# Optimization experiments

Hardware: AMD Instinct MI355X
Metric: run time of the kernel (lower is better)

Reference implementation:

```python
"""Hybrid interleaved decoder trunk: 4 post-norm (DeepNorm) layers alternating RWKV-7 time mixing (layers 0, 2) and causal differential attention with a shared T5 relative-position bias (layers 1, 3). Every layer is followed by a gated MLP with a causal depthwise conv (width 3) on the gate branch.
Input  x: (BATCH, SEQ, D_MODEL) float32.
Output   : (BATCH, SEQ, D_MODEL) float32.
"""
import math
import jax, jax.numpy as jnp
from jax import lax

D_MODEL = 2048
BATCH = 2
SEQ = 8192
DEPTH = 4

N_MIXERS = 2
N_RWKV = (DEPTH + 1) // 2
N_DIFF = DEPTH // 2
RWKV_HEAD = 64
RWKV_HEADS = D_MODEL // RWKV_HEAD
LORA_DECAY = 96
LORA_AAA = 96
LORA_MV = 64
LORA_GATE = 128
GN_EPS = 64e-5
DIFF_QK = 128
DIFF_V = 256
DIFF_HEADS = D_MODEL // DIFF_V
Q_BLOCK = 128
REL_BUCKETS = 32
REL_MAX_EXACT = 16
REL_MAX_DIST = 128
D_FF = ((8 * D_MODEL // 3 + 127) // 128) * 128
CONV_W = 3
LN_EPS = 1e-5
ALPHA = (2 * DEPTH) ** 0.25
BETA = (8 * DEPTH) ** -0.25


def layer_norm(x, g, b):
    xf = x.astype(jnp.float32)
    mu = xf.mean(-1, keepdims=True)
    var = jnp.square(xf - mu).mean(-1, keepdims=True)
    return ((xf - mu) * lax.rsqrt(var + LN_EPS) * g + b).astype(x.dtype)


def token_shift(x):
    return jnp.pad(x, ((0, 0), (1, 0), (0, 0)))[:, :-1]


def wkv7_scan(r, decay, k, v, a_vec, b_vec):
    """RWKV-7 state recurrence. All inputs (B, T, H, N). State S: (B, H, N_v, N_k).
    S_t = S_{t-1} (diag(w_t) + a_t^T b_t) + v_t^T k_t ;  y_t = S_t r_t."""
    B, T, H, N = r.shape

    def step(S, inp):
        r_t, w_t, k_t, v_t, a_t, b_t = inp
        sa = jnp.einsum('bhij,bhj->bhi', S, a_t)
        S = S * w_t[:, :, None, :] + sa[..., None] * b_t[:, :, None, :] + v_t[..., None] * k_t[:, :, None, :]
        y = jnp.einsum('bhij,bhj->bhi', S, r_t)
        return S, y

    xs = tuple(jnp.moveaxis(t.astype(jnp.float32), 1, 0) for t in (r, decay, k, v, a_vec, b_vec))
    S0 = jnp.zeros((B, H, N, N), jnp.float32)
    _, y = lax.scan(step, S0, xs)
    return jnp.moveaxis(y, 0, 1)


def rwkv7_mix(x, v_first, vres, mu, w_rkv, w0, w1, w2, a0, a1, a2, g1, g2, k_k, k_a, r_k, lnx_g, lnx_b, w_o):
    B, T, D = x.shape
    H, N = RWKV_HEADS, RWKV_HEAD
    xx = token_shift(x) - x
    xr, xw, xk, xv, xa, xg = (x + xx * mu[i] for i in range(6))
    r = xr @ w_rkv[0]
    k = xk @ w_rkv[1]
    v = xv @ w_rkv[2]
    w = -jax.nn.softplus(-(w0 + jnp.tanh(xw @ w1) @ w2)) - 0.5
    if vres is None:
        v_first = v
    else:
        v0, v1, v2 = vres
        v = v + (v_first - v) * jax.nn.sigmoid(v0 + (xv @ v1) @ v2)
    a = jax.nn.sigmoid(a0 + (xa @ a1) @ a2)
    g = jax.nn.sigmoid(xg @ g1) @ g2
    kk = (k * k_k).reshape(B, T, H, N).astype(jnp.float32)
    kk = kk / jnp.maximum(jnp.sqrt(jnp.sum(kk * kk, -1, keepdims=True)), 1e-12)
    k = k * (1 + (a - 1) * k_a)
    r_h = r.reshape(B, T, H, N)
    k_h = k.reshape(B, T, H, N)
    v_h = v.reshape(B, T, H, N)
    a_h = a.reshape(B, T, H, N).astype(jnp.float32)
    decay = jnp.exp(-jnp.exp(w.astype(jnp.float32))).reshape(B, T, H, N)
    y = wkv7_scan(r_h, decay, k_h, v_h, -kk, kk * a_h)
    mean = y.mean(-1, keepdims=True)
    var = jnp.square(y - mean).mean(-1, keepdims=True)
    y = ((y - mean) * lax.rsqrt(var + GN_EPS)).reshape(B, T, D) * lnx_g + lnx_b
    bonus = jnp.sum(r_h * k_h * r_k, -1, keepdims=True) * v_h
    y = (y + bonus.reshape(B, T, D)).astype(x.dtype)
    return (y * g) @ w_o, v_first


def rel_bucket(dist):
    n = jnp.maximum(dist, 0)
    large = REL_MAX_EXACT + (jnp.log(jnp.maximum(n, 1).astype(jnp.float32) / REL_MAX_EXACT)
                             / math.log(REL_MAX_DIST / REL_MAX_EXACT)
                             * (REL_BUCKETS - REL_MAX_EXACT)).astype(jnp.int32)
    large = jnp.minimum(large, REL_BUCKETS - 1)
    return jnp.where(n < REL_MAX_EXACT, n, large)


def diff_attn_mix(x, w_qkv, lam, subln_g, w_o, rel_bias, lambda_init):
    B, T, D = x.shape
    H = DIFF_HEADS
    q, k, v = jnp.split(x @ w_qkv, 3, axis=-1)
    q = q.reshape(B, T, H, 2, DIFF_QK) * (DIFF_QK ** -0.5)
    k = k.reshape(B, T, H, 2, DIFF_QK)
    v = v.reshape(B, T, H, DIFF_V)
    lamf = lam.astype(jnp.float32)
    lam_full = jnp.exp(jnp.sum(lamf[0] * lamf[1])) - jnp.exp(jnp.sum(lamf[2] * lamf[3])) + lambda_init
    k_pos = jnp.arange(T)
    n_blk = T // Q_BLOCK

    def block(i):
        start = i * Q_BLOCK
        q_blk = lax.dynamic_slice_in_dim(q, start, Q_BLOCK, axis=1)
        s = jnp.einsum('bqhcd,bkhcd->bhcqk', q_blk, k).astype(jnp.float32)
        dist = (start + jnp.arange(Q_BLOCK))[:, None] - k_pos[None, :]
        bias = jnp.transpose(rel_bias[rel_bucket(dist)], (2, 0, 1))
        s = s + bias[None, :, None].astype(jnp.float32)
        s = jnp.where(dist >= 0, s, -1e30)
        p = jax.nn.softmax(s, axis=-1)
        attn = p[:, :, 0] - lam_full * p[:, :, 1]
        return jnp.einsum('bhqk,bkhd->bqhd', attn.astype(v.dtype), v)

    o = lax.map(block, jnp.arange(n_blk))
    o = jnp.moveaxis(o, 0, 1).reshape(B, T, H, DIFF_V).astype(jnp.float32)
    o = o * lax.rsqrt(jnp.mean(o * o, -1, keepdims=True) + LN_EPS) * subln_g * (1.0 - lambda_init)
    return o.reshape(B, T, D).astype(x.dtype) @ w_o


def conv_glu(x, w_up, conv_w, conv_b, w_down):
    T = x.shape[1]
    u, g = jnp.split(x @ w_up, 2, axis=-1)
    gp = jnp.pad(g, ((0, 0), (CONV_W - 1, 0), (0, 0)))
    gc = conv_b
    for j in range(CONV_W):
        gc = gc + gp[:, j:j + T] * conv_w[j]
    return (u * jax.nn.gelu(gc)) @ w_down


def setup_inputs(seed: int = 0) -> dict:
    key = jax.random.key(seed)
    ks = iter(jax.random.split(key, 40))
    nrm = lambda shape, s: jax.random.normal(next(ks), shape, jnp.float32) * s
    D, H, N, F = D_MODEL, RWKV_HEADS, RWKV_HEAD, D_FF
    nv = max(N_RWKV - 1, 1)
    ramp = (jnp.arange(D, dtype=jnp.float32) / (D - 1)) ** 0.85
    return {
        "x": nrm((BATCH, SEQ, D), 1.0),
        "ln_g": 1.0 + nrm((DEPTH, 2, D), 0.05),
        "ln_b": nrm((DEPTH, 2, D), 0.02),
        "rw_mu": jax.random.uniform(next(ks), (N_RWKV, 6, D), jnp.float32),
        "rw_w_rkv": nrm((N_RWKV, 3, D, D), D ** -0.5),
        "rw_w0": -6.0 + 5.0 * ramp[None] + nrm((N_RWKV, D), 0.1),
        "rw_w1": nrm((N_RWKV, D, LORA_DECAY), D ** -0.5),
        "rw_w2": nrm((N_RWKV, LORA_DECAY, D), 0.1 * LORA_DECAY ** -0.5),
        "rw_a0": nrm((N_RWKV, D), 0.1),
        "rw_a1": nrm((N_RWKV, D, LORA_AAA), D ** -0.5),
        "rw_a2": nrm((N_RWKV, LORA_AAA, D), 0.3 * LORA_AAA ** -0.5),
        "rw_v0": nrm((nv, D), 0.1),
        "rw_v1": nrm((nv, D, LORA_MV), D ** -0.5),
        "rw_v2": nrm((nv, LORA_MV, D), 0.3 * LORA_MV ** -0.5),
        "rw_g1": nrm((N_RWKV, D, LORA_GATE), D ** -0.5),
        "rw_g2": nrm((N_RWKV, LORA_GATE, D), LORA_GATE ** -0.5),
        "rw_k_k": 0.85 + nrm((N_RWKV, D), 0.05),
        "rw_k_a": 1.0 + nrm((N_RWKV, D), 0.05),
        "rw_r_k": nrm((N_RWKV, H, N), 0.1),
        "rw_lnx_g": 1.0 + nrm((N_RWKV, D), 0.05),
        "rw_lnx_b": nrm((N_RWKV, D), 0.02),
        "rw_w_o": nrm((N_RWKV, D, D), BETA * D ** -0.5),
        "da_w_qkv": nrm((N_DIFF, D, 3 * D), D ** -0.5),
        "da_lam": nrm((N_DIFF, 4, DIFF_QK), 0.1),
        "da_subln_g": 1.0 + nrm((N_DIFF, DIFF_V), 0.05),
        "da_w_o": nrm((N_DIFF, D, D), BETA * D ** -0.5),
        "rel_bias": nrm((REL_BUCKETS, DIFF_HEADS), 0.5),
        "ff_w_up": nrm((DEPTH, D, 2 * F), D ** -0.5),
        "ff_conv_w": nrm((DEPTH, CONV_W, F), CONV_W ** -0.5),
        "ff_conv_b": nrm((DEPTH, F), 0.02),
        "ff_w_down": nrm((DEPTH, F, D), BETA * F ** -0.5),
    }


def reference(x, ln_g, ln_b, rw_mu, rw_w_rkv, rw_w0, rw_w1, rw_w2, rw_a0, rw_a1, rw_a2,
              rw_v0, rw_v1, rw_v2, rw_g1, rw_g2, rw_k_k, rw_k_a, rw_r_k, rw_lnx_g, rw_lnx_b, rw_w_o,
              da_w_qkv, da_lam, da_subln_g, da_w_o, rel_bias,
              ff_w_up, ff_conv_w, ff_conv_b, ff_w_down):
    v_first = None
    for i in range(DEPTH):
        j = i // N_MIXERS
        if i % N_MIXERS == 0:
            vres = None if j == 0 else (rw_v0[j - 1], rw_v1[j - 1], rw_v2[j - 1])
            h, v_first = rwkv7_mix(x, v_first, vres, rw_mu[j], rw_w_rkv[j], rw_w0[j], rw_w1[j], rw_w2[j],
                                   rw_a0[j], rw_a1[j], rw_a2[j], rw_g1[j], rw_g2[j], rw_k_k[j], rw_k_a[j],
                                   rw_r_k[j], rw_lnx_g[j], rw_lnx_b[j], rw_w_o[j])
        else:
            lambda_init = 0.8 - 0.6 * math.exp(-0.3 * i)
            h = diff_attn_mix(x, da_w_qkv[j], da_lam[j], da_subln_g[j], da_w_o[j], rel_bias, lambda_init)
        x = layer_norm(ALPHA * x + h, ln_g[i, 0], ln_b[i, 0])
        x = layer_norm(ALPHA * x + conv_glu(x, ff_w_up[i], ff_conv_w[i], ff_conv_b[i], ff_w_down[i]),
                       ln_g[i, 1], ln_b[i, 1])
    return x
```

## Files before the change

kernel.hip:

```cpp
#include <hip/hip_runtime.h>
#include <hip/hip_cooperative_groups.h>
#include <cstdio>
namespace cg = cooperative_groups;

#define LAS __attribute__((address_space(3)))
#define GAS __attribute__((address_space(1)))
typedef _Float16 h16;
typedef _Float16 h16x8 __attribute__((ext_vector_type(8)));
typedef _Float16 h16x4 __attribute__((ext_vector_type(4)));
typedef float f32x4 __attribute__((ext_vector_type(4)));
typedef float f32x2 __attribute__((ext_vector_type(2)));
typedef float f32x16 __attribute__((ext_vector_type(16)));
typedef unsigned u32x4 __attribute__((ext_vector_type(4)));

constexpr int MTOK = 16384, DM = 2048, SEQ = 8192, FF = 5504, LDC1 = 7168;
constexpr float ALPHA = 1.681792830507429f;
constexpr float LOG2E = 1.4426950408889634f;
constexpr float QSCALE = 0.08838834764831845f * LOG2E;
constexpr int LDS_BYTES = 155648;
#define PROBE_MASK 0x0000

constexpr size_t W_B1 = 0, W_B2 = 29360128, W_WO = 33554432, W_UP = 41943040, W_DN = 87031808;
constexpr size_t WS_W16 = 0, WS_X = 117440512, WS_PRE = WS_X + 134217728, WS_XH = WS_PRE + 134217728, WS_VF = WS_XH + 67108864,
                 WS_R1 = WS_VF + 67108864, WS_R2 = WS_R1 + 402653184, WS_Y = WS_R2 + 234881024, WS_BAR = WS_Y + 134217728, WS_END = WS_BAR + 16384;
constexpr size_t R1_DEC = 0, R1_A = 134217728, R1_G = R1_A + 67108864, R1_AA = R1_G + 67108864, R1_YG = R1_AA + 67108864;

struct Params {
    const float* in[31];
    float* out;
    unsigned char* ws;
    int ph_lo, ph_hi;
};

__device__ __forceinline__ int otid() { int t = (int)threadIdx.x; asm volatile("" : "+v"(t)); return t; }
__device__ __forceinline__ int obid() { int t = (int)blockIdx.x; asm volatile("" : "+s"(t)); return t; }
__device__ __forceinline__ float wave_sum(float x) {
#pragma unroll
    for (int o = 32; o >= 1; o >>= 1) x += __shfl_xor(x, o);
    return x;
}
__device__ __forceinline__ float grp16_sum(float x) {
#pragma unroll
    for (int o = 8; o >= 1; o >>= 1) x += __shfl_xor(x, o);
    return x;
}
template <int CTRL> __device__ __forceinline__ float dpp_f(float x) { return __int_as_float(__builtin_amdgcn_update_dpp(0, __float_as_int(x), CTRL, 0xF, 0xF, true)); }
__device__ __forceinline__ float row16_sum(float x) { x += dpp_f<0xB1>(x); x += dpp_f<0x4E>(x); x += dpp_f<0x141>(x); x += dpp_f<0x140>(x); return x; }
__device__ __forceinline__ float sigmoidf_(float x) { return 1.0f / (1.0f + __expf(-x)); }

namespace pg8 {
constexpr int BM = 256, BK = 64, HALF = 128, HTB = HALF * BK * 2, NXCD = 8, WGM = 4;
__device__ __forceinline__ int lds_byte(int r, int c) { const int st = (r >> 4) * 2 + (c >> 5), rr = r & 15, cc = c & 31, ob = rr * 64 + cc * 2; return st * 1024 + (ob ^ (((ob >> 9) & 1) << 5)); }
__device__ __forceinline__ void stage_rc(int b, int& R, int& C) { const int st = b / 1024, sb = b % 1024, swz = sb ^ (((sb >> 9) & 1) << 5); R = (st >> 1) * 16 + swz / 64; C = (st & 1) * 32 + (swz % 64) / 2; }
__device__ __forceinline__ int perm32(int rho) { const int n = rho >> 4, i = rho & 15; return 8 * (i >> 2) + 4 * n + (i & 3); }
struct Unit { int pm, pn; };
struct Order {
    int nM, nN, nwg, G, c;
    __device__ void init(int M, int N, int G_, int c_) { nM = M / BM; nN = N / BM; nwg = nM * nN; G = G_; c = c_; }
    __device__ bool next(int i, Unit& u) const {
        const long L = (long)i * G + c; if (L >= nwg) return false;
        int wgid = (int)L; { const int q = nwg / NXCD, r = nwg % NXCD, xcd = wgid % NXCD, off = wgid / NXCD; wgid = (xcd < r ? xcd * (q + 1) : r * (q + 1) + (xcd - r) * q) + off; }
        const int nig = WGM * nN, gid = wgid / nig, fm = gid * WGM, gsz = (nM - fm) < WGM ? (nM - fm) : WGM;
        u.pm = fm + ((wgid % nig) % gsz); u.pn = (wgid % nig) / gsz; return true;
    }
};

template <class Epi, class AMap>
__device__ __forceinline__ void gemm_phase(LAS unsigned char* lds, const AMap am, const int lda, const h16* Bt, const int ldb, const int M, const int N, const int K, const Epi& E) {
    const int tid = otid(), wid = __builtin_amdgcn_readfirstlane(tid >> 6), lane = tid & 63, wr = wid >> 2, wc = wid & 3, fr = lane & 15, fq = lane >> 4;
    const int nt = K / BK;
    Order S; S.init(M, N, (int)gridDim.x, obid());
    unsigned voffA[2], voffB[2];
#pragma unroll
    for (int i = 0; i < 2; ++i) { int R, C; stage_rc(tid * 16 + i * 8192, R, C); const int Rb = Epi::PERM ? ((R & ~31) + perm32(R & 31)) : R;
        voffA[i] = (unsigned)(R * lda + C) * 2u; voffB[i] = (unsigned)(Rb * ldb + C) * 2u; }
    const size_t kstep = (size_t)(BK * 2);
    const size_t hstepA = (size_t)HALF * lda * 2, hstepB = (size_t)HALF * ldb * 2;
    const size_t tstepA = 2 * hstepA, tstepB = 2 * hstepB;
    const unsigned ldsw = (unsigned)wid * 1024u;
    const int aoff = lds_byte(wr * 64 + fr, fq * 8), boff = lds_byte(wc * 32 + fr, fq * 8);
#define PG8_SA(b, h) (((b) * 2 + (h)) * HTB)
#define PG8_SB(b, h) ((4 + (b) * 2 + (h)) * HTB)
#define PG8_STAGE(bufoff, gbase, voff) do { _Pragma("unroll") for (int _i = 0; _i < 2; ++_i) \
        __builtin_amdgcn_global_load_lds((const unsigned*)((const char*)(gbase) + (voff)[_i]), (LAS unsigned*)(lds + (bufoff) + ldsw + _i * 8192), 16, 0, 0); } while (0)
#define PG8_LDA(dst, b, h) do { _Pragma("unroll") for (int m = 0; m < 4; ++m) _Pragma("unroll") for (int k = 0; k < 2; ++k) dst[m][k] = *(const LAS h16x8*)(lds + PG8_SA(b, h) + aoff + m * 2048 + k * 1024); } while (0)
#define PG8_LDB(dst, b, h) do { _Pragma("unroll") for (int n = 0; n < 2; ++n) _Pragma("unroll") for (int k = 0; k < 2; ++k) dst[n][k] = *(const LAS h16x8*)(lds + PG8_SB(b, h) + boff + n * 2048 + k * 1024); } while (0)
#define PG8_MMA(ai, bj, At, Bt_) do { __builtin_amdgcn_s_setprio(1); _Pragma("unroll") for (int m = 0; m < 4; ++m) _Pragma("unroll") for (int n = 0; n < 2; ++n) _Pragma("unroll") for (int k = 0; k < 2; ++k) \
        acc[ai][bj][m][n] = __builtin_amdgcn_mfma_f32_16x16x32_f16(Bt_[n][k], At[m][k], acc[ai][bj][m][n], 0, 0, 0); __builtin_amdgcn_s_setprio(0); } while (0)
#define PG8_WAIT_V(n) asm volatile("s_waitcnt vmcnt(" #n ")" ::: "memory")
#define PG8_WAIT_L(n) asm volatile("s_waitcnt lgkmcnt(" #n ")" ::: "memory")
#define PG8_BAR __builtin_amdgcn_s_barrier()
#define PG8_SCHED __builtin_amdgcn_sched_barrier(0)
    Unit cur, nxt; int ui = 0;
    if (!S.next(0, cur)) return;
    f32x4 acc[2][2][4][2];
#pragma unroll
    for (int a = 0; a < 2; ++a)
#pragma unroll
        for (int b = 0; b < 2; ++b)
#pragma unroll
            for (int m = 0; m < 4; ++m)
#pragma unroll
// ... 248 lines not shown
                        const float g = acc[ai][1][m][n][e];
                        r1[n][e] = dpp_f<0x121>(g); r2[n][e] = dpp_f<0x122>(g);
                        const float g1 = fr >= 1 ? r1[n][e] : p1[n][e], g2 = fr >= 2 ? r2[n][e] : p2[n][e];
                        const float gc = bb[n][e] + g2 * w0[n][e] + g1 * w1[n][e] + g * w2[n][e];
                        o[n][e] = gelu_mul(acc[ai][0][m][n][e], gc);
                    }
                if (m > 0 || fr >= 2) *(u32x4*)(ACT + (size_t)row * FF + f0) = pack8(o[0], o[1]);
                if (m == 0 && fr < 2) { h16* sp = SIDE + ((size_t)(row >> 6) * 4 + 2 + fr) * (2 * FF) + f0;
                    *(u32x4*)sp = pack8(acc[ai][0][m][0], acc[ai][0][m][1]); *(u32x4*)(sp + FF) = pack8(acc[ai][1][m][0], acc[ai][1][m][1]); }
                if (m == 3 && fr >= 14) { h16* sp = SIDE + ((size_t)(row >> 6) * 4 + (fr - 14)) * (2 * FF) + FF + f0;
                    *(u32x4*)sp = pack8(acc[ai][1][m][0], acc[ai][1][m][1]); }
#pragma unroll
                for (int n = 0; n < 2; ++n) { p1[n] = r1[n]; p2[n] = r2[n]; }
            }
        }
    }
};
__device__ __forceinline__ void convfix_phase(const h16* SIDE, h16* ACT, const float* cw, const float* cb) {
    constexpr int NCG = FF / 8, NT = 256 * 2 * NCG;
    for (int task = obid() * 512 + otid(); task < NT; task += gridDim.x * 512) {
        const int cgi = task % NCG, j = (task / NCG) & 1, gidx = task / (2 * NCG), f = cgi * 8;
        const bool first = (gidx & 127) == 0;
        const h16* cur = SIDE + ((size_t)gidx * 4 + 2 + j) * (2 * FF) + f;
        const h16x8 uh = *(const h16x8*)cur, g0h = *(const h16x8*)(cur + FF);
        h16x8 g1h = {}, g2h = {};
        if (j == 0) { if (!first) { g1h = *(const h16x8*)(SIDE + ((size_t)(gidx - 1) * 4 + 1) * (2 * FF) + FF + f); g2h = *(const h16x8*)(SIDE + ((size_t)(gidx - 1) * 4 + 0) * (2 * FF) + FF + f); } }
        else { g1h = *(const h16x8*)(SIDE + ((size_t)gidx * 4 + 2) * (2 * FF) + FF + f); if (!first) g2h = *(const h16x8*)(SIDE + ((size_t)(gidx - 1) * 4 + 1) * (2 * FF) + FF + f); }
        h16x8 o;
#pragma unroll
        for (int e = 0; e < 8; ++e) {
            const float gc = cb[f + e] + (float)g2h[e] * cw[f + e] + (float)g1h[e] * cw[FF + f + e] + (float)g0h[e] * cw[2 * FF + f + e];
            o[e] = (h16)gelu_mul((float)uh[e], gc);
        }
        *(h16x8*)(ACT + ((size_t)gidx * 64 + j) * FF + f) = o;
    }
}
struct EpiQKV {
    static constexpr bool PERM = true;
    h16* Qb; h16* Kb; h16* Vt;
    __device__ __forceinline__ void operator()(const f32x4 (&acc)[2][2][4][2], const Unit& u, int wr, int wc, int fr, int fq) const {
        const int row0 = u.pm * 256 + wr * 64 + fr; const int part = u.pn >> 3; const int colt = (u.pn & 7) * 256 + wc * 32 + 8 * fq;
#pragma unroll
        for (int ai = 0; ai < 2; ++ai)
#pragma unroll
            for (int m = 0; m < 4; ++m) { const int row = row0 + ai * 128 + m * 16;
#pragma unroll
                for (int bj = 0; bj < 2; ++bj) { const int c = colt + bj * 128;
                    if (part == 0) *(u32x4*)(Qb + (size_t)row * DM + c) = pack8(acc[ai][bj][m][0] * QSCALE, acc[ai][bj][m][1] * QSCALE);
                    else if (part == 1) *(u32x4*)(Kb + (size_t)row * DM + c) = pack8(acc[ai][bj][m][0], acc[ai][bj][m][1]);
                    else {
                        const int b = row >> 13, t = row & 8191, hd = c >> 8, dv = c & 255;
                        const int pos = (t & ~12) | ((t & 4) << 1) | ((t & 8) >> 1);
                        h16* vp = Vt + ((size_t)((b * 8 + hd) * 256 + dv)) * SEQ + pos;
#pragma unroll
                        for (int j = 0; j < 4; ++j) { vp[(size_t)j * SEQ] = (h16)acc[ai][bj][m][0][j]; vp[(size_t)(4 + j) * SEQ] = (h16)acc[ai][bj][m][1][j]; }
                    } } }
    }
};

__device__ __forceinline__ void cvt_job(LAS unsigned char* lds, const float* src, int Ks, int Ns, h16* dst, int Kd, int Nd, int remap = 0) {
    LAS h16* tile = (LAS h16*)lds;
    const int tid = otid(), tk = Kd >> 6, tn = Nd >> 6;
    for (int t = obid(); t < tk * tn; t += gridDim.x) {
        const int k0 = (t % tk) * 64, n0 = (t / tk) * 64;
#pragma unroll
        for (int i = 0; i < 2; ++i) {
            const int idx = tid + 512 * i, kr = idx >> 4, nc = (idx & 15) * 4, k = k0 + kr, n = n0 + nc;
            f32x4 v = (f32x4){0.f, 0.f, 0.f, 0.f};
            if (k < Ks && n < Ns) v = *(const f32x4*)(src + (size_t)k * Ns + n);
            tile[kr * 66 + nc + 0] = (h16)v[0]; tile[kr * 66 + nc + 1] = (h16)v[1]; tile[kr * 66 + nc + 2] = (h16)v[2]; tile[kr * 66 + nc + 3] = (h16)v[3];
        }
        __syncthreads();
        { const int n = tid >> 3, kg = tid & 7; h16x8 o;
#pragma unroll
          for (int e = 0; e < 8; ++e) o[e] = tile[(kg * 8 + e) * 66 + n];
          const int no = n0 + n;
          const int nd = remap == 0 ? no : (remap == 1 ? (no < FF ? (no >> 7) * 256 + (no & 127) : ((no - FF) >> 7) * 256 + 128 + ((no - FF) & 127))
                                                      : ((no & ~255) | ((no & 32) << 2) | ((no & 192) >> 1) | (no & 31)));
          *(h16x8*)(dst + (size_t)nd * Kd + k0 + kg * 8) = o; }
        __syncthreads();
    }
}
__device__ __forceinline__ void cvt_layer(LAS unsigned char* lds, const Params& p, int layer) {
    h16* W = (h16*)(p.ws + WS_W16);
    const int j = layer >> 1;
    if ((layer & 1) == 0) {
        h16* B1 = (h16*)((char*)W + W_B1); h16* B2 = (h16*)((char*)W + W_B2);
        for (int i = 0; i < 3; ++i) cvt_job(lds, p.in[4] + ((size_t)j * 3 + i) * DM * DM, DM, DM, B1 + (size_t)i * DM * DM, DM, DM);
        cvt_job(lds, p.in[6] + (size_t)j * DM * 96, DM, 96, B1 + (size_t)6144 * DM, DM, 256);
        cvt_job(lds, p.in[9] + (size_t)j * DM * 96, DM, 96, B1 + (size_t)6400 * DM, DM, 256);
        cvt_job(lds, p.in[14] + (size_t)j * DM * 128, DM, 128, B1 + (size_t)6656 * DM, DM, 256);
        cvt_job(lds, p.in[7] + (size_t)j * 96 * DM, 96, DM, B2, 256, DM);
        cvt_job(lds, p.in[10] + (size_t)j * 96 * DM, 96, DM, B2 + (size_t)2048 * 256, 256, DM, 2);
        cvt_job(lds, p.in[15] + (size_t)j * 128 * DM, 128, DM, B2 + (size_t)4096 * 256, 256, DM);
        if (j > 0) {
            cvt_job(lds, p.in[12] + (size_t)(j - 1) * DM * 64, DM, 64, B1 + (size_t)6912 * DM, DM, 256);
            cvt_job(lds, p.in[13] + (size_t)(j - 1) * 64 * DM, 64, DM, B2 + (size_t)6144 * 256, 256, DM);
        }
        cvt_job(lds, p.in[21] + (size_t)j * DM * DM, DM, DM, (h16*)((char*)W + W_WO), DM, DM);
    } else {
        cvt_job(lds, p.in[22] + (size_t)j * DM * 6144, DM, 6144, (h16*)((char*)W + W_B1), DM, 6144);
        cvt_job(lds, p.in[25] + (size_t)j * DM * DM, DM, DM, (h16*)((char*)W + W_WO), DM, DM);
    }
    cvt_job(lds, p.in[27] + (size_t)layer * DM * 2 * FF, DM, 2 * FF, (h16*)((char*)W + W_UP), DM, 2 * FF, 1);
    cvt_job(lds, p.in[30] + (size_t)layer * FF * DM, FF, DM, (h16*)((char*)W + W_DN), FF, DM);
}

template <bool LN>
__device__ __forceinline__ void ln_row(const void* src, size_t row, int lane, const float* g, const float* bt, f32x4 (&v)[8]) {
    if (LN) {
        const h16x4* sp = (const h16x4*)((const h16*)src + row * DM);
#pragma unroll
        for (int i = 0; i < 8; ++i) { const h16x4 t = sp[i * 64 + lane]; v[i] = (f32x4){(float)t[0], (float)t[1], (float)t[2], (float)t[3]}; }
        float s = 0.f;
#pragma unroll
        for (int i = 0; i < 8; ++i) s += (v[i][0] + v[i][1]) + (v[i][2] + v[i][3]);
        const float mean = wave_sum(s) * (1.0f / DM);
        float q = 0.f;
#pragma unroll
        for (int i = 0; i < 8; ++i) { v[i] = v[i] - mean; q += (v[i][0] * v[i][0] + v[i][1] * v[i][1]) + (v[i][2] * v[i][2] + v[i][3] * v[i][3]); }
        const float rstd = rsqrtf(wave_sum(q) * (1.0f / DM) + 1e-5f);
#pragma unroll
        for (int i = 0; i < 8; ++i) { const f32x4 gg = ((const f32x4*)g)[i * 64 + lane], bb = ((const f32x4*)bt)[i * 64 + lane]; v[i] = v[i] * rstd * gg + bb; }
    } else {
        const f32x4* sp = (const f32x4*)((const float*)src + row * DM);
#pragma unroll
        for (int i = 0; i < 8; ++i) v[i] = sp[i * 64 + lane];
    }
}
__device__ __forceinline__ void ln_load16(const void* src, size_t row, int lane, h16x4 (&t)[8]) {
    const h16x4* sp = (const h16x4*)((const h16*)src + row * DM);
#pragma unroll
    for (int i = 0; i < 8; ++i) t[i] = sp[i * 64 + lane];
}
__device__ __forceinline__ void ln_apply16(const h16x4 (&t)[8], int lane, const float* g, const float* bt, f32x4 (&v)[8]) {
#pragma unroll
    for (int i = 0; i < 8; ++i) v[i] = (f32x4){(float)t[i][0], (float)t[i][1], (float)t[i][2], (float)t[i][3]};
    float s = 0.f;
#pragma unroll
    for (int i = 0; i < 8; ++i) s += (v[i][0] + v[i][1]) + (v[i][2] + v[i][3]);
    const float mean = wave_sum(s) * (1.0f / DM);
    float q = 0.f;
#pragma unroll
    for (int i = 0; i < 8; ++i) { v[i] = v[i] - mean; q += (v[i][0] * v[i][0] + v[i][1] * v[i][1]) + (v[i][2] * v[i][2] + v[i][3] * v[i][3]); }
    const float rstd = rsqrtf(wave_sum(q) * (1.0f / DM) + 1e-5f);
#pragma unroll
    for (int i = 0; i < 8; ++i) { const f32x4 gg = ((const f32x4*)g)[i * 64 + lane], bb = ((const f32x4*)bt)[i * 64 + lane]; v[i] = v[i] * rstd * gg + bb; }
}
template <bool LN>
__device__ __forceinline__ void ln_phase(const void* src, const float* g, const float* bt, float* xout, h16* xh, const float* mu, h16* mix) {
    const int lane = otid() & 63, gw = obid() * 8 + (otid() >> 6), GW = gridDim.x * 8;
    for (int ch = gw; ch < MTOK / 8; ch += GW) {
        const size_t t0 = (size_t)ch * 8;
        f32x4 prev[8], cur[8];
        if (mix) {
            if ((t0 & (SEQ - 1)) == 0) {
#pragma unroll
                for (int i = 0; i < 8; ++i) prev[i] = (f32x4){0.f, 0.f, 0.f, 0.f};
            } else ln_row<LN>(src, t0 - 1, lane, g, bt, prev);
        }
        h16x4 raw[8], rawn[8];
        if (LN) ln_load16(src, t0, lane, raw);
#pragma unroll 1
        for (int r = 0; r < 8; ++r) {
            const size_t row = t0 + r;
            asm volatile("" ::: "memory");
            if (LN) {
                ln_load16(src, t0 + (r < 7 ? r + 1 : 7), lane, rawn);
                ln_apply16(raw, lane, g, bt, cur);
#pragma unroll
                for (int i = 0; i < 8; ++i) raw[i] = rawn[i];
            } else ln_row<LN>(src, row, lane, g, bt, cur);
            if (xout) {
#pragma unroll
                for (int i = 0; i < 8; ++i) ((f32x4*)(xout + row * DM))[i * 64 + lane] = cur[i];
            }
            if (xh) {
#pragma unroll
                for (int i = 0; i < 8; ++i) { h16x4 o = {(h16)cur[i][0], (h16)cur[i][1], (h16)cur[i][2], (h16)cur[i][3]}; ((h16x4*)(xh + row * DM))[i * 64 + lane] = o; }
            }
            if (mix) {
#pragma unroll
                for (int i = 0; i < 8; ++i) {
                    asm volatile("" ::: "memory");
                    const f32x4 xx = prev[i] - cur[i];
#pragma unroll
                    for (int k = 0; k < 6; ++k) {
                        const f32x4 m4 = ((const f32x4*)(mu + (size_t)k * DM))[i * 64 + lane];
                        const f32x4 o4 = cur[i] + xx * m4;
                        h16x4 o = {(h16)o4[0], (h16)o4[1], (h16)o4[2], (h16)o4[3]};
                        ((h16x4*)(mix + ((size_t)k * MTOK + row) * DM))[i * 64 + lane] = o;
                    }
                    prev[i] = cur[i];
                }
            }
        }
    }
}

__device__ __forceinline__ void prep_phase(h16* C1, h16* Ab, h16* AA, h16* VF, const float* k_k, const float* k_a, bool first) {
    const int lane = otid() & 63, gw = obid() * 8 + (otid() >> 6), GW = gridDim.x * 8;
    for (int row = gw; row < MTOK; row += GW) {
#pragma unroll
        for (int i = 0; i < 8; ++i) {
            const int c = i * 256 + lane * 4;
            h16x4* kp = (h16x4*)(C1 + (size_t)row * LDC1 + 2048 + c);
            h16x4* ap = (h16x4*)(Ab + (size_t)row * DM + c);
            const h16x4 kh = *kp, ah = *ap;
            const f32x4 kkw = *(const f32x4*)(k_k + c), kaw = *(const f32x4*)(k_a + c);
            f32x4 k, a, kk;
#pragma unroll
            for (int e = 0; e < 4; ++e) { k[e] = (float)kh[e]; a[e] = (float)ah[e]; kk[e] = k[e] * kkw[e]; }
            float ss = (kk[0] * kk[0] + kk[1] * kk[1]) + (kk[2] * kk[2] + kk[3] * kk[3]);
            ss = grp16_sum(ss);
            const float inv = 1.0f / fmaxf(sqrtf(ss), 1e-12f);
            h16x4 ko, aao, bbo;
#pragma unroll
            for (int e = 0; e < 4; ++e) { const float kn = kk[e] * inv; ko[e] = (h16)(k[e] * (1.0f + (a[e] - 1.0f) * kaw[e])); aao[e] = (h16)(-kn); bbo[e] = (h16)(kn * a[e]); }
            *kp = ko; *ap = bbo; *(h16x4*)(AA + (size_t)row * DM + c) = aao;
            if (first) *(h16x4*)(VF + (size_t)row * DM + c) = *(const h16x4*)(C1 + (size_t)row * LDC1 + 4096 + c);
        }
    }
}

__device__ __forceinline__ void scan_phase(LAS unsigned char* lds, const h16* C1, const h16* DEC, const h16* AA, const h16* BB, float* Y) {
    constexpr int CH = 32, NCH = SEQ / CH, BUF = 18976;
    LAS float* L = (LAS float*)lds;
    const int tid = otid(), wid = tid >> 6, lane = tid & 63;
    for (int item = obid(); item < 256; item += gridDim.x) {
        const int b = item >> 7, h = (item >> 2) & 31, q = item & 3;
        const size_t row0 = (size_t)b * SEQ;
        __syncthreads();
        if (wid >= 4) {
            const int lt = tid - 256, s = lt >> 3, e8 = lt & 7;
            struct StReg { h16x8 r8, k8, a8, b8, v8, d8; };
            auto gload = [&](int c) -> StReg {
                StReg R;
                const size_t row = row0 + (size_t)c * CH + s;
                R.r8 = *(const h16x8*)(C1 + row * LDC1 + h * 64 + e8 * 8);
                R.k8 = *(const h16x8*)(C1 + row * LDC1 + 2048 + h * 64 + e8 * 8);
                { const int tn = c * CH + s + 1; const size_t rown = row0 + (size_t)(tn < SEQ ? tn : SEQ - 1);
                  R.a8 = *(const h16x8*)(AA + rown * DM + h * 64 + e8 * 8); }
                R.b8 = *(const h16x8*)(BB + row * DM + h * 64 + e8 * 8);
                R.d8 = *(const h16x8*)(DEC + row * DM + h * 64 + e8 * 8);
                R.v8 = (h16x8){};
                if (lt < 64) R.v8 = *(const h16x8*)(C1 + (row0 + (size_t)c * CH + (lt >> 1)) * LDC1 + 4096 + h * 64 + q * 16 + (lt & 1) * 8);
                return R;
            };
            auto lwrite = [&](const StReg& R, int bufi) {
                LAS float* Bf = L + bufi * BUF;
                LAS float* dst = Bf + s * 64 + e8 * 8;
                *(LAS f32x4*)(dst + 0 * 2048) = (f32x4){(float)R.r8[0], (float)R.r8[1], (float)R.r8[2], (float)R.r8[3]}; *(LAS f32x4*)(dst + 0 * 2048 + 4) = (f32x4){(float)R.r8[4], (float)R.r8[5], (float)R.r8[6], (float)R.r8[7]};
                *(LAS f32x4*)(dst + 1 * 2048) = (f32x4){__expf(-(float)R.d8[0]), __expf(-(float)R.d8[1]), __expf(-(float)R.d8[2]), __expf(-(float)R.d8[3])};
                *(LAS f32x4*)(dst + 1 * 2048 + 4) = (f32x4){__expf(-(float)R.d8[4]), __expf(-(float)R.d8[5]), __expf(-(float)R.d8[6]), __expf(-(float)R.d8[7])};
                *(LAS f32x4*)(dst + 2 * 2048) = (f32x4){(float)R.k8[0], (float)R.k8[1], (float)R.k8[2], (float)R.k8[3]}; *(LAS f32x4*)(dst + 2 * 2048 + 4) = (f32x4){(float)R.k8[4], (float)R.k8[5], (float)R.k8[6], (float)R.k8[7]};
                *(LAS f32x4*)(dst + 3 * 2048) = (f32x4){(float)R.a8[0], (float)R.a8[1], (float)R.a8[2], (float)R.a8[3]}; *(LAS f32x4*)(dst + 3 * 2048 + 4) = (f32x4){(float)R.a8[4], (float)R.a8[5], (float)R.a8[6], (float)R.a8[7]};
                *(LAS f32x4*)(dst + 4 * 2048) = (f32x4){(float)R.b8[0], (float)R.b8[1], (float)R.b8[2], (float)R.b8[3]}; *(LAS f32x4*)(dst + 4 * 2048 + 4) = (f32x4){(float)R.b8[4], (float)R.b8[5], (float)R.b8[6], (float)R.b8[7]};
                { float cp = 0.f;
#pragma unroll
                  for (int e = 0; e < 8; ++e) cp += (float)R.b8[e] * (float)R.a8[e];
                  cp += __shfl_xor(cp, 1); cp += __shfl_xor(cp, 2); cp += __shfl_xor(cp, 4);
                  if (e8 == 0) Bf[18944 + s] = cp; }
                if (lt < 64) { LAS float* vd = Bf + 10240 + (lt >> 1) * 16 + (lt & 1) * 8;
                    *(LAS f32x4*)vd = (f32x4){(float)R.v8[0], (float)R.v8[1], (float)R.v8[2], (float)R.v8[3]}; *(LAS f32x4*)(vd + 4) = (f32x4){(float)R.v8[4], (float)R.v8[5], (float)R.v8[6], (float)R.v8[7]}; }
            };
            auto yout = [&](int c, int bufi) {
#pragma unroll
                for (int o2 = 0; o2 < 2; ++o2) {
                    const int o = lt + 256 * o2, ys = o >> 4, yr = o & 15;
                    LAS float* yp = L + bufi * BUF + 10752 + o * 16;
                    f32x4 acc4 = *(LAS f32x4*)(yp + (((0 + (o >> 2)) & 3) << 2));
#pragma unroll
                    for (int i = 1; i < 4; ++i) acc4 += *(LAS f32x4*)(yp + (((i + (o >> 2)) & 3) << 2));
                    Y[(row0 + (size_t)c * CH + ys) * DM + h * 64 + q * 16 + yr] = (acc4[0] + acc4[1]) + (acc4[2] + acc4[3]);
                }
            };
            { const StReg R0 = gload(0); lwrite(R0, 0); }
            StReg RA = gload(1);
            __syncthreads();
            for (int c = 0; c < NCH; ++c) {
                StReg RB = RA;
                if (c + 2 < NCH) RB = gload(c + 2);
                if (c + 1 < NCH) lwrite(RA, (c + 1) & 1);
                if (c > 0) yout(c - 1, (c - 1) & 1);
                __syncthreads();
                RA = RB;
            }
            yout(NCH - 1, (NCH - 1) & 1);
        } else {
            const int jg = lane & 15, rl = wid * 4 + (lane >> 4);
            f32x2 Sa = (f32x2){0.f, 0.f}, Sb = (f32x2){0.f, 0.f};
            float sa = 0.f;
            __syncthreads();
            for (int c = 0; c < NCH; ++c) {
                LAS float* Bf = L + (c & 1) * BUF;
                LAS float* vec = Bf + jg * 4;
                f32x4 r4 = *(LAS f32x4*)(vec + 0 * 2048), w4 = *(LAS f32x4*)(vec + 1 * 2048), k4 = *(LAS f32x4*)(vec + 2 * 2048), a4 = *(LAS f32x4*)(vec + 3 * 2048), b4 = *(LAS f32x4*)(vec + 4 * 2048);
                float v = Bf[10240 + rl], cn = Bf[18944];
#pragma unroll 1
                for (int s0 = 0; s0 < CH; s0 += 8) {
                    float yv[8];
#pragma unroll
                    for (int u = 0; u < 8; ++u) {
                        const int s = s0 + u, sn = (s + 1 < CH) ? s + 1 : CH - 1;
                        const f32x4 r4n = *(LAS f32x4*)(vec + 0 * 2048 + sn * 64), w4n = *(LAS f32x4*)(vec + 1 * 2048 + sn * 64), k4n = *(LAS f32x4*)(vec + 2 * 2048 + sn * 64),
                                    a4n = *(LAS f32x4*)(vec + 3 * 2048 + sn * 64), b4n = *(LAS f32x4*)(vec + 4 * 2048 + sn * 64);
                        const float vn = Bf[10240 + sn * 16 + rl], cnn = Bf[18944 + sn];
                        const f32x2 aL = {a4[0], a4[1]}, aH = {a4[2], a4[3]}, wL = {w4[0], w4[1]}, wH = {w4[2], w4[3]}, kL = {k4[0], k4[1]}, kH = {k4[2], k4[3]},
                                    bL = {b4[0], b4[1]}, bH = {b4[2], b4[3]}, rL = {r4[0], r4[1]}, rH = {r4[2], r4[3]};
                        const f32x2 uL = Sa * wL + kL * v, uH = Sb * wH + kH * v;
                        const f32x2 dz = uL * aL + uH * aH;
                        const float z = row16_sum(dz[0] + dz[1]);
                        Sa = bL * sa + uL; Sb = bH * sa + uH;
                        const f32x2 dr = Sa * rL + Sb * rH;
                        yv[u] = dr[0] + dr[1];
                        sa = z + cn * sa;
                        r4 = r4n; w4 = w4n; k4 = k4n; a4 = a4n; b4 = b4n; v = vn; cn = cnn;
                    }
#pragma unroll
                    for (int u = 0; u < 8; ++u) Bf[10752 + ((s0 + u) * 16 + rl) * 16 + jg] = yv[u];
                }
                __syncthreads();
            }
        }
    }
}

__device__ __forceinline__ void gn_phase(const float* Y, const h16* C1, const h16* Gb, h16* YG, const float* r_k, const float* lnx_g, const float* lnx_b, h16* VFw) {
    const int lane = otid() & 63, gw = obid() * 8 + (otid() >> 6), GW = gridDim.x * 8;
    for (int row = gw; row < MTOK; row += GW) {
#pragma unroll
        for (int i = 0; i < 8; ++i) {
            const int c = i * 256 + lane * 4;
            const f32x4 y = *(const f32x4*)(Y + (size_t)row * DM + c);
            const h16x4 rh = *(const h16x4*)(C1 + (size_t)row * LDC1 + c), kh = *(const h16x4*)(C1 + (size_t)row * LDC1 + 2048 + c), vh = *(const h16x4*)(C1 + (size_t)row * LDC1 + 4096 + c);
            const h16x4 gh = *(const h16x4*)(Gb + (size_t)row * DM + c);
            const f32x4 rk = *(const f32x4*)(r_k + c), lg = *(const f32x4*)(lnx_g + c), lb = *(const f32x4*)(lnx_b + c);
            float s = (y[0] + y[1]) + (y[2] + y[3]);
            const float mean = grp16_sum(s) * (1.0f / 64.0f);
            const f32x4 d = y - mean;
            float qv = (d[0] * d[0] + d[1] * d[1]) + (d[2] * d[2] + d[3] * d[3]);
            const float rstd = rsqrtf(grp16_sum(qv) * (1.0f / 64.0f) + 64e-5f);
            float bs = 0.f;
#pragma unroll
            for (int e = 0; e < 4; ++e) bs += (float)rh[e] * (float)kh[e] * rk[e];
            bs = grp16_sum(bs);
            h16x4 o;
#pragma unroll
            for (int e = 0; e < 4; ++e) o[e] = (h16)((d[e] * rstd * lg[e] + lb[e] + bs * (float)vh[e]) * (float)gh[e]);
            *(h16x4*)(YG + (size_t)row * DM + c) = o;
            if (VFw) *(h16x4*)(VFw + (size_t)row * DM + c) = vh;
        }
    }
}

__device__ __forceinline__ void convglu_phase(const h16* U, h16* ACT, const float* cw, const float* cb) {
    constexpr int NCG = FF / 8, RC = 16, NT = (MTOK / RC) * NCG;
    for (int task = obid() * 512 + otid(); task < NT; task += gridDim.x * 512) {
        const int cgi = task % NCG, rc = task / NCG, f = cgi * 8, m0 = rc * RC;
        float w0[8], w1[8], w2[8], bb[8], g1[8], g2[8];
#pragma unroll
        for (int e = 0; e < 8; ++e) { w0[e] = cw[f + e]; w1[e] = cw[FF + f + e]; w2[e] = cw[2 * FF + f + e]; bb[e] = cb[f + e]; g1[e] = 0.f; g2[e] = 0.f; }
        if ((m0 & (SEQ - 1)) != 0) {
            const h16x8 a = *(const h16x8*)(U + (size_t)(m0 - 1) * (2 * FF) + FF + f), c2 = *(const h16x8*)(U + (size_t)(m0 - 2) * (2 * FF) + FF + f);
#pragma unroll
            for (int e = 0; e < 8; ++e) { g1[e] = (float)a[e]; g2[e] = (float)c2[e]; }
        }
// ... 183 lines not shown
struct XcdBarrier {
    unsigned* bar; unsigned x;
    volatile LAS unsigned* st;
};

__device__ __forceinline__ XcdBarrier xcd_barrier_post(unsigned* bar, volatile LAS unsigned* st) {
    XcdBarrier b; b.bar = bar; b.x = xb_xcc_id(); b.st = st;
    if (threadIdx.x == 0) (void)xb_add(&bar[XB_XCNT(b.x)], 1u);
    return b;
}
__device__ __forceinline__ void xcd_barrier_complete(unsigned* bar, unsigned x, unsigned& nloc, unsigned& nx) {
    const unsigned G = gridDim.x * gridDim.y * gridDim.z;
    unsigned sum, cnt, mine, sp = 0u;
    for (;;) {
        sum = 0u; cnt = 0u; mine = 0u;
#pragma unroll
        for (unsigned j = 0; j < 16; ++j) { const unsigned c = xb_ld(&bar[XB_XCNT(j)]); sum += c; cnt += (c > 0u) ? 1u : 0u; mine = (j == x) ? c : mine; }
        if (sum == G) break;
        __builtin_amdgcn_s_sleep(1);
        if ((++sp & 255u) == 0u) { if (xb_ld(&bar[XB_TMO])) break; if (sp > XB_SPIN_CAP) { atomicAdd(&bar[XB_TMO], 1u); break; } }
    }
    nloc = mine > 0u ? mine : 1u; nx = cnt > 0u ? cnt : 1u;
}

__device__ __forceinline__ void xcd_barrier(const XcdBarrier& b) {
    asm volatile("s_waitcnt vmcnt(0)" ::: "memory");
    __syncthreads();
    if (threadIdx.x == 0) {
        unsigned* bar = b.bar;
        __builtin_amdgcn_s_waitcnt(0);
        unsigned nloc = b.st[0], nx = b.st[1];
        if (nloc == 0u) { xcd_barrier_complete(bar, b.x, nloc, nx); b.st[0] = nloc; b.st[1] = nx; }
        const unsigned old = xb_add(&bar[XB_XSUB(b.x)], 1u);
        const unsigned gen = old / nloc;
        if (old + 1u == (gen + 1u) * nloc) {
            __builtin_amdgcn_fence(__ATOMIC_RELEASE, "agent");
            asm volatile("s_waitcnt vmcnt(0)" ::: "memory");
            const unsigned og = xb_add(&bar[XB_TOP], 1u);
            const unsigned tg = og / nx;
            if (og + 1u == (tg + 1u) * nx) xb_add(&bar[XB_TOPGEN], 1u);
            else XB_SPIN(xb_ld(&bar[XB_TOPGEN]) == tg, bar);
            __builtin_amdgcn_fence(__ATOMIC_ACQUIRE, "agent");
            xb_add(&bar[XB_XGEN(b.x)], 1u);
            asm volatile("s_waitcnt vmcnt(0)" ::: "memory");
        } else {
            XB_SPIN(xb_ld(&bar[XB_XGEN(b.x)]) == gen, bar);
            __builtin_amdgcn_fence(__ATOMIC_ACQUIRE, "agent");
            asm volatile("s_waitcnt vmcnt(0)" ::: "memory");
        }
    }
    __syncthreads();
}


__device__ __forceinline__ void gbar(unsigned* ctr, unsigned target) {
    asm volatile("s_waitcnt vmcnt(0)" ::: "memory");
    __syncthreads();
    if (threadIdx.x == 0) {
        __builtin_amdgcn_fence(__ATOMIC_RELEASE, "agent");
        asm volatile("s_waitcnt vmcnt(0)" ::: "memory");
        __hip_atomic_fetch_add(ctr, 1u, __ATOMIC_RELAXED, __HIP_MEMORY_SCOPE_AGENT);
        while (__hip_atomic_load(ctr, __ATOMIC_RELAXED, __HIP_MEMORY_SCOPE_AGENT) < target) __builtin_amdgcn_s_sleep(1);
        __builtin_amdgcn_fence(__ATOMIC_ACQUIRE, "agent");
        asm volatile("s_waitcnt vmcnt(0)" ::: "memory");
    }
    __syncthreads();
}

#ifndef ONLY_GI
#define ENG(k) true
#else
#define ENG(k) ((k) == ONLY_GI)
#endif
#ifndef ONLY_KIND
#define EN(k) true
#else
#define EN(k) ((k) == ONLY_KIND)
#endif
__global__ void __launch_bounds__(512, 2) fwd_megakernel(Params p) {
    extern __shared__ __attribute__((aligned(16))) unsigned char shm[];
    LAS unsigned char* lds = (LAS unsigned char*)shm;
    cg::grid_group grid = cg::this_grid();
    unsigned char* ws = p.ws;
    h16* W = (h16*)(ws + WS_W16);
    h16* PRE = (h16*)(ws + WS_PRE); h16* XH = (h16*)(ws + WS_XH); h16* VF = (h16*)(ws + WS_VF);
    unsigned char* R1 = ws + WS_R1; unsigned char* R2 = ws + WS_R2; float* Y = (float*)(ws + WS_Y);
    h16* MIX = (h16*)R1; h16* SIDE = (h16*)R1; h16* AO = (h16*)R1;
    h16* DEC = (h16*)(R1 + R1_DEC); h16* Ab = (h16*)(R1 + R1_A); h16* Gb = (h16*)(R1 + R1_G); h16* AA = (h16*)(R1 + R1_AA); h16* YG = (h16*)(R1 + R1_YG);
    h16* C1 = (h16*)R2; h16* ACT = (h16*)R2; h16* Qb = (h16*)R2; h16* Kb = Qb + (size_t)MTOK * DM; h16* Vt = Kb + (size_t)MTOK * DM;
    const h16* wB1 = (const h16*)((char*)W + W_B1); const h16* wB2 = (const h16*)((char*)W + W_B2); const h16* wWO = (const h16*)((char*)W + W_WO);
    const h16* wUP = (const h16*)((char*)W + W_UP); const h16* wDN = (const h16*)((char*)W + W_DN);

    volatile LAS unsigned* xst = (volatile LAS unsigned*)(lds + LDS_BYTES - 16);
    if (threadIdx.x == 0) { xst[0] = 0u; xst[1] = 0u; }
    __syncthreads();
    const XcdBarrier xb = xcd_barrier_post((unsigned*)(ws + WS_BAR), xst);
    for (int ph = p.ph_lo; ph < p.ph_hi; ++ph) {
        int layer, kind;
        if (ph < 11) { layer = 0; kind = (int)((0xDCBA9854210ull >> (4 * ph)) & 15ull); }
        else if (ph < 19) { layer = 1; kind = (int)((0xDCBA9876ull >> (4 * (ph - 11))) & 15ull); }
        else if (ph < 29) { layer = 2; kind = (int)((0xDCBA985421ull >> (4 * (ph - 19))) & 15ull); }
        else { layer = 3; kind = (int)((0xDCBA9876ull >> (4 * (ph - 29))) & 15ull); }
        const int j = layer >> 1;
        const int nrep = ((PROBE_MASK >> kind) & 1) ? 2 : 1;
        for (int rep = 0; rep < nrep; ++rep)
        switch (kind) {
        case 0: if (EN(0)) {
            cvt_layer(lds, p, 0);
            ln_phase<false>(p.in[0], nullptr, nullptr, nullptr, XH, p.in[3], MIX);
        } break;
        case 1: if (EN(1)) {
            AMapMix am{(const char*)MIX}; EpiG1 e{C1};
            pg8::gemm_phase(lds, am, DM, wB1, DM, MTOK, j == 0 ? 6912 : 7168, DM, e);
        } break;
        case 2: if (EN(2)) {
            const float* w0 = p.in[5] + (size_t)j * DM; const float* a0 = p.in[8] + (size_t)j * DM; const float* v0 = p.in[11] + (size_t)(j > 0 ? j - 1 : 0) * DM;
            int k2 = 256; asm volatile("" : "+s"(k2));
            if (ENG(0)) { AMapOne am{(const char*)(C1 + 6144)}; EpiG2<0> e{DEC, Ab, Gb, C1, VF, w0, a0, v0, AA, p.in[16] + (size_t)j * DM, p.in[17] + (size_t)j * DM}; pg8::gemm_phase(lds, am, LDC1, wB2, 256, MTOK, DM, k2, e); }
            if (ENG(1)) { AMapOne am{(const char*)(C1 + 6400)}; EpiG2<1> e{DEC, Ab, Gb, C1, VF, w0, a0, v0, AA, p.in[16] + (size_t)j * DM, p.in[17] + (size_t)j * DM}; pg8::gemm_phase(lds, am, LDC1, wB2 + (size_t)2048 * 256, 256, MTOK, DM, k2, e); }
            if (ENG(2)) { AMapOne am{(const char*)(C1 + 6656)}; EpiG2<2> e{DEC, Ab, Gb, C1, VF, w0, a0, v0, AA, p.in[16] + (size_t)j * DM, p.in[17] + (size_t)j * DM}; pg8::gemm_phase(lds, am, LDC1, wB2 + (size_t)4096 * 256, 256, MTOK, DM, k2, e); }
            if (ENG(3) && j > 0) { AMapOne am{(const char*)(C1 + 6912)}; EpiG2<3> e{DEC, Ab, Gb, C1, VF, w0, a0, v0, AA, p.in[16] + (size_t)j * DM, p.in[17] + (size_t)j * DM}; pg8::gemm_phase(lds, am, LDC1, wB2 + (size_t)6144 * 256, 256, MTOK, DM, k2, e); }
        } break;
        case 3: if (EN(3)) prep_phase(C1, Ab, AA, VF, p.in[16] + (size_t)j * DM, p.in[17] + (size_t)j * DM, j == 0); break;
        case 4: if (EN(4)) scan_phase(lds, C1, DEC, AA, Ab, Y); break;
        case 5: if (EN(5)) gn_phase(Y, C1, Gb, YG, p.in[18] + (size_t)j * DM, p.in[19] + (size_t)j * DM, p.in[20] + (size_t)j * DM, j == 0 ? VF : nullptr); break;
        case 6: if (EN(6)) {
            AMapOne am{(const char*)XH}; EpiQKV e{Qb, Kb, Vt};
            pg8::gemm_phase(lds, am, DM, wB1, DM, MTOK, 6144, DM, e);
        } break;
        case 7: if (EN(7)) {
            const float li = layer == 1 ? 0.35550906759096926f : 0.5560581861995943f;
            attn_phase(lds, Qb, Kb, Vt, AO, p.in[26], p.in[23] + (size_t)j * 512, p.in[24] + (size_t)j * 256, li);
        } break;
        case 8: if (EN(8)) {
            AMapOne am{(const char*)((layer & 1) ? AO : YG)}; EpiRes e{XH, PRE};
            pg8::gemm_phase(lds, am, DM, wWO, DM, MTOK, DM, DM, e);
        } break;
        case 9: case 13: if (EN(9)) {
            const int sub = kind == 9 ? 0 : 1;
            const float* g = p.in[1] + (size_t)(layer * 2 + sub) * DM; const float* bt = p.in[2] + (size_t)(layer * 2 + sub) * DM;
            float* xo = nullptr; h16* xh = XH; const float* mu = nullptr; h16* mx = nullptr;
            if (kind == 13) {
                if (layer == 3) { xo = p.out; xh = nullptr; }
                else {
                    cvt_layer(lds, p, layer + 1);
                    if (layer == 1) { mu = p.in[3] + (size_t)1 * 6 * DM; mx = MIX; }
                }
            }
            ln_phase<true>(PRE, g, bt, xo, xh, mu, mx);
        } break;
        case 10: if (EN(10)) {
            AMapOne am{(const char*)XH}; EpiUpConv e{ACT, SIDE, p.in[28] + (size_t)layer * 3 * FF, p.in[29] + (size_t)layer * FF};
            pg8::gemm_phase(lds, am, DM, wUP, DM, MTOK, 2 * FF, DM, e);
        } break;
        case 11: if (EN(11)) convfix_phase(SIDE, ACT, p.in[28] + (size_t)layer * 3 * FF, p.in[29] + (size_t)layer * FF); break;
        case 12: if (EN(12)) {
            AMapOne am{(const char*)ACT}; EpiRes e{XH, PRE};
            pg8::gemm_phase(lds, am, FF, wDN, FF, MTOK, DM, FF, e);
        } break;
        }
        if (ph + 1 < p.ph_hi) {
            if (ph == p.ph_lo) grid.sync();
            else xcd_barrier(xb);
        }
    }
}

constexpr int NPHASES = 37;

extern "C" void kernel_launch(void* const* d_in, const int* in_sizes, int n_in, void* d_out, int out_size, void* d_ws, size_t ws_size, hipStream_t stream) {
    static int grid_blocks = 0;
    if (!grid_blocks) {
        if (n_in != 31 || ws_size < WS_END) { fprintf(stderr, "kernel_launch: unexpected n_in %d / ws_size %zu (need %zu)\n", n_in, ws_size, (size_t)WS_END); grid_blocks = -1; return; }
        int dev = 0, cus = 0, per_cu = 0;
        hipGetDevice(&dev);
        hipDeviceGetAttribute(&cus, hipDeviceAttributeMultiprocessorCount, dev);
        if (hipFuncSetAttribute((const void*)fwd_megakernel, hipFuncAttributeMaxDynamicSharedMemorySize, LDS_BYTES) != hipSuccess) { fprintf(stderr, "kernel_launch: hipFuncSetAttribute failed\n"); grid_blocks = -1; return; }
        if (hipOccupancyMaxActiveBlocksPerMultiprocessor(&per_cu, (const void*)fwd_megakernel, 512, LDS_BYTES) != hipSuccess || per_cu < 1) { fprintf(stderr, "kernel_launch: occupancy query gave %d\n", per_cu); per_cu = 1; (void)hipGetLastError(); }
        grid_blocks = cus * per_cu;
        if (grid_blocks > 256) grid_blocks = 256;
    }
    if (grid_blocks < 0) return;
    Params p{};
    for (int i = 0; i < 31; ++i) p.in[i] = (const float*)d_in[i];
    p.out = (float*)d_out; p.ws = (unsigned char*)d_ws; p.ph_lo = 0; p.ph_hi = NPHASES;
    if (hipMemsetAsync((char*)d_ws + WS_BAR, 0, 16384, stream) != hipSuccess) { fprintf(stderr, "kernel_launch: memset failed\n"); return; }
    void* args[] = {&p};
    hipError_t e = hipLaunchCooperativeKernel((const void*)fwd_megakernel, dim3(grid_blocks), dim3(512), args, LDS_BYTES, stream);
    if (e != hipSuccess) fprintf(stderr, "cooperative launch failed: %s (grid %d)\n", hipGetErrorString(e), grid_blocks);
}
```

Before: 11.47 ms.

## Overlap next-layer weight conversion with the RWKV scan phase

Moves the fp32-to-fp16 conversion of the next attention layer's weights (QKV, WO, up, down) out of the post-LN phase and into idle slots of the WKV scan loop. Each scan workgroup converts small 16x32 tiles into a second weight buffer placed in the WS_X region, so odd layers read from that buffer. This targets the serial weight-conversion cost by hiding it behind the latency-bound scan, at the cost of extra LDS, extra memory traffic during the scan, and a dependence on WS_X being free.

```diff
diff --git a/kernel.hip b/kernel.hip
--- a/kernel.hip
+++ b/kernel.hip
@@ -17,7 +17,7 @@
 constexpr float ALPHA = 1.681792830507429f;
 constexpr float LOG2E = 1.4426950408889634f;
 constexpr float QSCALE = 0.08838834764831845f * LOG2E;
-constexpr int LDS_BYTES = 155648;
+constexpr int LDS_BYTES = 157696;
 #define PROBE_MASK 0x0000
 
 constexpr size_t W_B1 = 0, W_B2 = 29360128, W_WO = 33554432, W_UP = 41943040, W_DN = 87031808;
@@ -432,7 +432,7 @@
     }
 }
 __device__ __forceinline__ void cvt_layer(LAS unsigned char* lds, const Params& p, int layer) {
-    h16* W = (h16*)(p.ws + WS_W16);
+    h16* W = (h16*)(p.ws + ((layer & 1) ? WS_X : WS_W16));
     const int j = layer >> 1;
     if ((layer & 1) == 0) {
         h16* B1 = (h16*)((char*)W + W_B1); h16* B2 = (h16*)((char*)W + W_B2);
@@ -573,7 +573,8 @@
     }
 }
 
-__device__ __forceinline__ void scan_phase(LAS unsigned char* lds, const h16* C1, const h16* DEC, const h16* AA, const h16* BB, float* Y) {
+__device__ __forceinline__ void scan_phase(LAS unsigned char* lds, const h16* C1, const h16* DEC, const h16* AA, const h16* BB, float* Y,
+                                           const float* sQKV, const float* sWO, const float* sUP, const float* sDN, char* Wn) {
     constexpr int CH = 32, NCH = SEQ / CH, BUF = 18976;
     LAS float* L = (LAS float*)lds;
     const int tid = otid(), wid = tid >> 6, lane = tid & 63;
@@ -625,6 +626,28 @@
                     Y[(row0 + (size_t)c * CH + ys) * DM + h * 64 + q * 16 + yr] = (acc4[0] + acc4[1]) + (acc4[2] + acc4[3]);
                 }
             };
+            const int lw = (lt >> 6), wgl = item * 4 + lw;
+            LAS h16* ctile = (LAS h16*)(lds + 2 * BUF * 4) + lw * 512;
+            auto cvt_small = [&](int tix) {
+                constexpr int T0 = 128 * 192, T1 = 128 * 64, T2 = 128 * 344, T3 = 344 * 64;
+                if (tix >= T0 + T1 + T2 + T3) return;
+                const float* src; h16* dst; int Ks, Ns, rm = 0, t = tix;
+                if (t < T0) { src = sQKV; dst = (h16*)(Wn + W_B1); Ks = DM; Ns = 6144; }
+                else if (t < T0 + T1) { t -= T0; src = sWO; dst = (h16*)(Wn + W_WO); Ks = DM; Ns = DM; }
+                else if (t < T0 + T1 + T2) { t -= T0 + T1; src = sUP; dst = (h16*)(Wn + W_UP); Ks = DM; Ns = 2 * FF; rm = 1; }
+                else { t -= T0 + T1 + T2; src = sDN; dst = (h16*)(Wn + W_DN); Ks = FF; Ns = DM; }
+                const int tk = Ks >> 4, k0 = (t % tk) * 16, n0 = (t / tk) * 32;
+                const int ln = lt & 63, kr = ln >> 3, nc = (ln & 7) * 4;
+                const f32x4 v0 = *(const f32x4*)(src + (size_t)(k0 + kr) * Ns + n0 + nc), v1 = *(const f32x4*)(src + (size_t)(k0 + kr + 8) * Ns + n0 + nc);
+#pragma unroll
+                for (int e = 0; e < 4; ++e) { ctile[(nc + e) * 16 + kr] = (h16)v0[e]; ctile[(nc + e) * 16 + kr + 8] = (h16)v1[e]; }
+                asm volatile("s_waitcnt lgkmcnt(0)" ::: "memory");
+                const int n = ln & 31, hf = ln >> 5, no = n0 + n;
+                const h16x8 o = *(LAS h16x8*)(ctile + n * 16 + hf * 8);
+                const int nd = rm == 0 ? no : (no < FF ? (no >> 7) * 256 + (no & 127) : ((no - FF) >> 7) * 256 + 128 + ((no - FF) & 127));
+                *(h16x8*)(dst + (size_t)nd * Ks + k0 + hf * 8) = o;
+                asm volatile("s_waitcnt lgkmcnt(0)" ::: "memory");
+            };
             { const StReg R0 = gload(0); lwrite(R0, 0); }
             StReg RA = gload(1);
             __syncthreads();
@@ -633,6 +656,7 @@
                 if (c + 2 < NCH) RB = gload(c + 2);
                 if (c + 1 < NCH) lwrite(RA, (c + 1) & 1);
                 if (c > 0) yout(c - 1, (c - 1) & 1);
+                if (Wn && (c & 1) == 0) cvt_small(wgl + 1024 * (c >> 1));
                 __syncthreads();
                 RA = RB;
             }
@@ -982,14 +1006,11 @@
     LAS unsigned char* lds = (LAS unsigned char*)shm;
     cg::grid_group grid = cg::this_grid();
     unsigned char* ws = p.ws;
-    h16* W = (h16*)(ws + WS_W16);
     h16* PRE = (h16*)(ws + WS_PRE); h16* XH = (h16*)(ws + WS_XH); h16* VF = (h16*)(ws + WS_VF);
     unsigned char* R1 = ws + WS_R1; unsigned char* R2 = ws + WS_R2; float* Y = (float*)(ws + WS_Y);
     h16* MIX = (h16*)R1; h16* SIDE = (h16*)R1; h16* AO = (h16*)R1;
     h16* DEC = (h16*)(R1 + R1_DEC); h16* Ab = (h16*)(R1 + R1_A); h16* Gb = (h16*)(R1 + R1_G); h16* AA = (h16*)(R1 + R1_AA); h16* YG = (h16*)(R1 + R1_YG);
     h16* C1 = (h16*)R2; h16* ACT = (h16*)R2; h16* Qb = (h16*)R2; h16* Kb = Qb + (size_t)MTOK * DM; h16* Vt = Kb + (size_t)MTOK * DM;
-    const h16* wB1 = (const h16*)((char*)W + W_B1); const h16* wB2 = (const h16*)((char*)W + W_B2); const h16* wWO = (const h16*)((char*)W + W_WO);
-    const h16* wUP = (const h16*)((char*)W + W_UP); const h16* wDN = (const h16*)((char*)W + W_DN);
 
     volatile LAS unsigned* xst = (volatile LAS unsigned*)(lds + LDS_BYTES - 16);
     if (threadIdx.x == 0) { xst[0] = 0u; xst[1] = 0u; }
@@ -1002,6 +1023,9 @@
         else if (ph < 29) { layer = 2; kind = (int)((0xDCBA985421ull >> (4 * (ph - 19))) & 15ull); }
         else { layer = 3; kind = (int)((0xDCBA9876ull >> (4 * (ph - 29))) & 15ull); }
         const int j = layer >> 1;
+        const char* W = (const char*)(ws + ((layer & 1) ? WS_X : WS_W16));
+        const h16* wB1 = (const h16*)(W + W_B1); const h16* wB2 = (const h16*)(W + W_B2); const h16* wWO = (const h16*)(W + W_WO);
+        const h16* wUP = (const h16*)(W + W_UP); const h16* wDN = (const h16*)(W + W_DN);
         const int nrep = ((PROBE_MASK >> kind) & 1) ? 2 : 1;
         for (int rep = 0; rep < nrep; ++rep)
         switch (kind) {
@@ -1022,7 +1046,7 @@
             if (ENG(3) && j > 0) { AMapOne am{(const char*)(C1 + 6912)}; EpiG2<3> e{DEC, Ab, Gb, C1, VF, w0, a0, v0, AA, p.in[16] + (size_t)j * DM, p.in[17] + (size_t)j * DM}; pg8::gemm_phase(lds, am, LDC1, wB2 + (size_t)6144 * 256, 256, MTOK, DM, k2, e); }
         } break;
         case 3: if (EN(3)) prep_phase(C1, Ab, AA, VF, p.in[16] + (size_t)j * DM, p.in[17] + (size_t)j * DM, j == 0); break;
-        case 4: if (EN(4)) scan_phase(lds, C1, DEC, AA, Ab, Y); break;
+        case 4: if (EN(4)) scan_phase(lds, C1, DEC, AA, Ab, Y, p.in[22] + (size_t)j * DM * 6144, p.in[25] + (size_t)j * DM * DM, p.in[27] + (size_t)(layer + 1) * DM * 2 * FF, p.in[30] + (size_t)(layer + 1) * FF * DM, (char*)(ws + WS_X)); break;
         case 5: if (EN(5)) gn_phase(Y, C1, Gb, YG, p.in[18] + (size_t)j * DM, p.in[19] + (size_t)j * DM, p.in[20] + (size_t)j * DM, j == 0 ? VF : nullptr); break;
         case 6: if (EN(6)) {
             AMapOne am{(const char*)XH}; EpiQKV e{Qb, Kb, Vt};
@@ -1043,7 +1067,7 @@
             if (kind == 13) {
                 if (layer == 3) { xo = p.out; xh = nullptr; }
                 else {
-                    cvt_layer(lds, p, layer + 1);
+                    if (layer == 1) cvt_layer(lds, p, layer + 1);
                     if (layer == 1) { mu = p.in[3] + (size_t)1 * 6 * DM; mx = MIX; }
                 }
             }
```

Result: no change. 11.39 ms (-0.7%).
